# Kernel optimization log

Hardware: AMD Instinct MI355X
Metric: run time of the kernel (lower is better)

Reference implementation:

```python
"""Hybrid decoder trunk: DEPTH layers, each a parallel-branch token-mixing sub-layer followed by a squared-ReLU MLP sub-layer.

Token-mixing sub-layer (Griffin-style parallel merge):
  h = adaLN(RMSNorm(x), c)
  z = h @ W_in   (one combined projection; columns partitioned among the GLA heads, DSA heads,
                  DSA indexer and the two branch gates)
  y_gla = GLA(z)   chunked gated linear attention, 4 heads, output width D_MODEL
  y_dsa = DSA(z)   lightning-indexer top-k sparse attention over gathered MLA-style latent keys,
                   16 heads, T5 relative bias, output width D_MODEL
  x = x + gate1(c) * ((sigmoid(g_gla) * y_gla + sigmoid(g_dsa) * y_dsa) @ W_out)
Channel sub-layer: x = x + gate2(c) * (relu(adaLN(RMSNorm(x), c) @ W1)^2 @ W2)
Final RMSNorm.

Inputs: x (BATCH, SEQ, D_MODEL), c (BATCH, D_MODEL), per-layer weights stacked on a leading DEPTH axis,
one T5 relative-bias table (REL_BUCKETS, DSA_HEADS) shared by all layers.
Output: (BATCH, SEQ, D_MODEL).
"""
import math
import jax, jax.numpy as jnp
from jax import lax

D_MODEL = 2048
BATCH = 2
SEQ = 4096
DEPTH = 2

GLA_HEADS = 4
GLA_HEAD_K = D_MODEL // (2 * GLA_HEADS)
GLA_HEAD_V = D_MODEL // GLA_HEADS
GLA_GATE_RANK = 16
GLA_GATE_NORMALIZER = 16.0
GLA_CHUNK = 64
GLA_QK_W = GLA_HEADS * GLA_HEAD_K
GLA_V_W = GLA_HEADS * GLA_HEAD_V

DSA_HEADS = 16
DSA_HEAD_DIM = D_MODEL // DSA_HEADS
DSA_LATENT = 256
DSA_TOPK = 256
DSA_Q_BLOCK = 128
IDX_HEADS = 16
IDX_DIM = 64
DSA_Q_W = DSA_HEADS * DSA_LATENT

REL_BUCKETS = 32
REL_MAX_DIST = 128

D_FF = 4 * D_MODEL
N_MOD = 6
EPS = 1e-6

IN_SIZES = (GLA_QK_W, GLA_QK_W, GLA_V_W, GLA_GATE_RANK, GLA_V_W,
            DSA_Q_W, DSA_LATENT, IDX_HEADS * IDX_DIM, IDX_DIM, IDX_HEADS,
            D_MODEL, D_MODEL)
N_IN = sum(IN_SIZES)


def rms_norm(x, g):
    xf = x.astype(jnp.float32)
    y = xf * lax.rsqrt(jnp.mean(xf * xf, axis=-1, keepdims=True) + EPS)
    return (y * g.astype(jnp.float32)).astype(x.dtype)


def split_cols(z):
    parts, off = [], 0
    for s in IN_SIZES:
        parts.append(z[..., off:off + s])
        off += s
    return parts


def rel_bucket(dist):
    """T5 unidirectional bucket of a non-negative distance t - s (int32)."""
    max_exact = REL_BUCKETS // 2
    d = jnp.maximum(dist, 0)
    df = jnp.maximum(d, 1).astype(jnp.float32)
    large = max_exact + (jnp.log(df / max_exact) / math.log(REL_MAX_DIST / max_exact)
                         * (REL_BUCKETS - max_exact)).astype(jnp.int32)
    large = jnp.minimum(large, REL_BUCKETS - 1)
    return jnp.where(d < max_exact, d, large)


def gla_branch(q, k, v, a_low, r, w_a2, b_a, g_norm):
    """Chunked gated linear attention. q,k: (B,S,GLA_QK_W); v,r: (B,S,GLA_V_W). Returns (B,S,GLA_V_W)."""
    B, S, _ = q.shape
    H, dk, dv, C = GLA_HEADS, GLA_HEAD_K, GLA_HEAD_V, GLA_CHUNK
    n = S // C
    f32 = jnp.float32
    qf = q.reshape(B, S, H, dk).astype(f32) * (dk ** -0.5)
    kf = k.reshape(B, S, H, dk).astype(f32)
    vf = v.reshape(B, S, H, dv).astype(f32)
    g = jax.nn.log_sigmoid((a_low @ w_a2 + b_a).astype(f32)) / GLA_GATE_NORMALIZER
    g = g.reshape(B, S, H, dk)

    def to_chunks(t):
        return t.reshape(B, n, C, H, t.shape[-1]).transpose(1, 0, 3, 2, 4)

    tril = jnp.tril(jnp.ones((C, C), dtype=bool))

    def step(state, inp):
        qc, kc, vc, gc = inp
        b = jnp.cumsum(gc, axis=2)
        o_inter = jnp.einsum('bhcd,bhde->bhce', qc * jnp.exp(b), state)
        diff = b[:, :, :, None, :] - b[:, :, None, :, :]
        decay = jnp.exp(jnp.where(tril[:, :, None], diff, -jnp.inf))
        attn = jnp.sum(qc[:, :, :, None, :] * kc[:, :, None, :, :] * decay, axis=-1)
        o = o_inter + jnp.einsum('bhij,bhje->bhie', attn, vc)
        b_last = b[:, :, -1:, :]
        state = (jnp.exp(b_last[:, :, 0, :])[..., None] * state
                 + jnp.einsum('bhcd,bhce->bhde', kc * jnp.exp(b_last - b), vc))
        return state, o

    state0 = jnp.zeros((B, H, dk, dv), f32)
    _, o = lax.scan(step, state0, (to_chunks(qf), to_chunks(kf), to_chunks(vf), to_chunks(g)))
    o = o.transpose(1, 0, 3, 2, 4).reshape(B, S, H, dv)
    o = o * lax.rsqrt(jnp.mean(o * o, axis=-1, keepdims=True) + EPS) * g_norm.astype(f32)
    o = o.reshape(B, S, GLA_V_W) * jax.nn.silu(r.astype(f32))
    return o.astype(q.dtype)


def dsa_branch(q_lat, kv_lat, iq, ik, iw, kv_g, w_uv, rel_bias):
    """Indexer-selected sparse attention. q_lat: (B,S,H*L); kv_lat: (B,S,L); iq: (B,S,Hi*Di);
    ik: (B,S,Di); iw: (B,S,Hi). Returns (B,S,DSA_HEADS*DSA_HEAD_DIM)."""
    B, S, _ = q_lat.shape
    k_sel = min(DSA_TOPK, S // 4)
    nb = S // DSA_Q_BLOCK
    f32 = jnp.float32
    kv = rms_norm(kv_lat, kv_g)
    q4 = q_lat.reshape(B, S, DSA_HEADS, DSA_LATENT)
    iq4 = iq.reshape(B, S, IDX_HEADS, IDX_DIM)
    kpos = jnp.arange(S, dtype=jnp.int32)

    def blocks(t):
        return t.reshape(B, nb, DSA_Q_BLOCK, *t.shape[2:]).swapaxes(0, 1)

    def one_block(inp):
        qb, iqb, iwb, start = inp
        qpos = start + jnp.arange(DSA_Q_BLOCK, dtype=jnp.int32)
        idx_logits = jax.nn.relu(jnp.einsum('bqhd,bkd->bqhk', iqb, ik).astype(f32) * (IDX_DIM ** -0.5))
        score = jnp.einsum('bqh,bqhk->bqk', iwb.astype(f32) * (IDX_HEADS ** -0.5), idx_logits)
        score = jnp.where(kpos[None, None, :] <= qpos[None, :, None], score, -jnp.inf)
        _, idx = lax.top_k(score, k_sel)
        sel = jax.vmap(lambda kvb, ib: kvb[ib])(kv, idx)
        rel = qpos[None, :, None] - idx
        bias = jnp.moveaxis(rel_bias[rel_bucket(rel)], -1, 2)
        logits = (jnp.einsum('bqhl,bqkl->bqhk', qb, sel).astype(f32) * (DSA_LATENT ** -0.5)
                  + bias.astype(f32))
        valid = (rel >= 0)[:, :, None, :]
        probs = jax.nn.softmax(jnp.where(valid, logits, -jnp.inf), axis=-1).astype(sel.dtype)
        o_lat = jnp.einsum('bqhk,bqkl->bqhl', probs, sel)
        o = jnp.einsum('bqhl,hld->bqhd', o_lat, w_uv)
        return o.reshape(B, DSA_Q_BLOCK, DSA_HEADS * DSA_HEAD_DIM)

    starts = jnp.arange(nb, dtype=jnp.int32) * DSA_Q_BLOCK
    out = lax.map(one_block, (blocks(q4), blocks(iq4), blocks(iw), starts))
    return out.swapaxes(0, 1).reshape(B, S, DSA_HEADS * DSA_HEAD_DIM)


def setup_inputs(seed: int = 0) -> dict:
    key = jax.random.key(seed)
    ks = jax.random.split(key, 17)
    f32 = jnp.float32
    D = D_MODEL
    nrm = lambda k, shape, s: jax.random.normal(k, shape, f32) * s
    return {
        "x": nrm(ks[0], (BATCH, SEQ, D), 1.0),
        "c": nrm(ks[1], (BATCH, D), 1.0),
        "w_mod": nrm(ks[2], (DEPTH, D, N_MOD * D), 0.5 * D ** -0.5),
        "b_mod": nrm(ks[3], (DEPTH, N_MOD * D), 0.02),
        "norm1_g": 1.0 + nrm(ks[4], (DEPTH, D), 0.02),
        "w_in": nrm(ks[5], (DEPTH, D, N_IN), D ** -0.5),
        "w_gate_up": nrm(ks[6], (DEPTH, GLA_GATE_RANK, GLA_QK_W), GLA_GATE_RANK ** -0.5),
        "b_gate": nrm(ks[7], (DEPTH, GLA_QK_W), 0.1),
        "gla_norm_g": 1.0 + nrm(ks[8], (DEPTH, GLA_HEAD_V), 0.02),
        "kv_norm_g": 1.0 + nrm(ks[9], (DEPTH, DSA_LATENT), 0.02),
        "w_uv": nrm(ks[10], (DEPTH, DSA_HEADS, DSA_LATENT, DSA_HEAD_DIM), DSA_LATENT ** -0.5),
        "w_out": nrm(ks[11], (DEPTH, D, D), D ** -0.5),
        "norm2_g": 1.0 + nrm(ks[12], (DEPTH, D), 0.02),
        "w_ff1": nrm(ks[13], (DEPTH, D, D_FF), D ** -0.5),
        "w_ff2": nrm(ks[14], (DEPTH, D_FF, D), D_FF ** -0.5),
        "rel_bias": nrm(ks[15], (REL_BUCKETS, DSA_HEADS), 0.5),
        "final_g": 1.0 + nrm(ks[16], (D,), 0.02),
    }


def reference(x, c, w_mod, b_mod, norm1_g, w_in, w_gate_up, b_gate, gla_norm_g, kv_norm_g,
              w_uv, w_out, norm2_g, w_ff1, w_ff2, rel_bias, final_g):
    c_act = jax.nn.silu(c)
    for l in range(DEPTH):
        mod = c_act @ w_mod[l] + b_mod[l]
        sh1, sc1, gt1, sh2, sc2, gt2 = [m[:, None, :] for m in jnp.split(mod, N_MOD, axis=-1)]

        h = rms_norm(x, norm1_g[l]) * (1.0 + sc1) + sh1
        (q_g, k_g, v_g, a_low, r_g, q_lat, kv_lat, iq, ik, iw,
         g_gla, g_dsa) = split_cols(h @ w_in[l])
        y_gla = gla_branch(q_g, k_g, v_g, a_low, r_g, w_gate_up[l], b_gate[l], gla_norm_g[l])
        y_dsa = dsa_branch(q_lat, kv_lat, iq, ik, iw, kv_norm_g[l], w_uv[l], rel_bias)
        merged = jax.nn.sigmoid(g_gla) * y_gla + jax.nn.sigmoid(g_dsa) * y_dsa
        x = x + gt1 * (merged @ w_out[l])

        h = rms_norm(x, norm2_g[l]) * (1.0 + sc2) + sh2
        u = jnp.square(jax.nn.relu(h @ w_ff1[l]))
        x = x + gt2 * (u @ w_ff2[l])
    return rms_norm(x, final_g)
```

## Files before the change

kernel.hip:

```cpp
#include <hip/hip_runtime.h>
#include <hip/hip_cooperative_groups.h>
#include <cstdio>
#include <cstdint>
namespace cg = cooperative_groups;
#ifndef MK_SINGLE
#define MK_SINGLE 1
#endif
__device__ __forceinline__ int TIDX() { int t = threadIdx.x; asm volatile("" : "+v"(t)); return t; }
__device__ __forceinline__ int BIDX() { int t = blockIdx.x; asm volatile("" : "+s"(t)); return t; }
namespace pg8 {
#define PG8_LAS __attribute__((address_space(3)))
typedef unsigned short bf16_t;
typedef short bf16x8 __attribute__((ext_vector_type(8)));
typedef float f32x4 __attribute__((ext_vector_type(4)));
typedef unsigned u32x4 __attribute__((ext_vector_type(4)));
constexpr int BM = 256, BK = 64, HALF = 128, HTB = HALF * BK * 2  , STAGE_BYTES = 8 * HTB, NXCD = 8, WGM = 8;

__host__ __device__ __forceinline__ int lds_byte(int r, int c) { const int st = (r >> 4) * 2 + (c >> 5), rr = r & 15, cc = c & 31, ob = rr * 64 + cc * 2; return st * 1024 + (ob ^ (((ob >> 9) & 1) << 5)); }
__host__ __device__ __forceinline__ void stage_rc(int b, int& R, int& C) { const int st = b / 1024, sb = b % 1024, swz = sb ^ (((sb >> 9) & 1) << 5); R = (st >> 1) * 16 + swz / 64; C = (st & 1) * 32 + (swz % 64) / 2; }
__host__ __device__ __forceinline__ int perm32(int rho) { const int n = rho >> 4, i = rho & 15; return 8 * (i >> 2) + 4 * n + (i & 3); }

struct Unit { int pm, pn; };
struct Gemm { const bf16_t* A; const bf16_t* Bt; int M, N, K; };

// ... 387 lines not shown
    const bf16_t* Z = (const bf16_t*)(p.ws + WS_Z);
    float* AL = (float*)smem;
    float* TOT = (float*)(smem + 4096);
    bf16_t* KST = (bf16_t*)(smem + 6144);
    bf16_t* QS = (bf16_t*)(smem + 43008);
    bf16_t* KI = (bf16_t*)(smem + 76800);
    bf16_t* VT = (bf16_t*)(smem + 43008);
    bf16_t* QT = (bf16_t*)(p.ws + WS_QT) + ((size_t)(b * 4 + h) * SEQ + c * 64) * 256; bf16_t* AM = (bf16_t*)(p.ws + WS_AM); bf16_t* VTG = (bf16_t*)(p.ws + WS_VT) + (size_t)u * 32768; float* DEC = (float*)(p.ws + WS_DEC); bf16_t* UT = (bf16_t*)(p.ws + WS_UT);
    for (int i = tid; i < 1024; i += 512) AL[i] = bf2f(Z[(size_t)(t0 + (i >> 4)) * NINP + ZA + (i & 15)]);
#pragma unroll
    for (int k = 0; k < 4; ++k) { const int i = tid + 512 * k, row = i >> 5, ch = i & 31; const bf16_t* zr = Z + (size_t)(t0 + row) * NINP + h * 256 + ch * 8;
        *(u32x4*)(QS + row * 264 + ch * 8) = *(const u32x4*)(zr + ZQ); *(u32x4*)(KI + row * 264 + ch * 8) = *(const u32x4*)(zr + ZK); }
    const int d = tid & 255, half = tid >> 8;
    float w[16];
#pragma unroll
    for (int r = 0; r < 16; ++r) w[r] = p.w_gate_up[((size_t)l * 16 + r) * 1024 + h * 256 + d];
    const float bias = p.b_gate[l * 1024 + h * 256 + d];
    __syncthreads();
    float g[32];
    {   float sum = 0.f;
#pragma unroll
        for (int pl = 0; pl < 32; ++pl) { const int pos = half * 32 + pl; float x = bias;
#pragma unroll
            for (int r = 0; r < 16; ++r) x += AL[pos * 16 + r] * w[r];
            g[pl] = logsig_fast(x) * (1.f / 16.f); sum += g[pl]; }
        TOT[half * 256 + d] = sum; }
    __syncthreads();
    {   const float blast = TOT[d] + TOT[256 + d], eb = __expf(blast); float run = half ? TOT[d] : 0.f;
#pragma unroll
        for (int p8 = 0; p8 < 4; ++p8) { unsigned ks[8];
#pragma unroll
            for (int e = 0; e < 8; ++e) { const int pl = p8 * 8 + e, pos = half * 32 + pl;
                run += g[pl];
                const float er = __expf(run), ier = __builtin_amdgcn_rcpf(er);
                const float qv = bf2f(QS[pos * 264 + d]), kv = bf2f(KI[pos * 264 + d]);
                QS[pos * 264 + d] = (bf16_t)f2bf(qv * 0.0625f * er);
                KI[pos * 264 + d] = (bf16_t)f2bf(kv * ier);
                ks[e] = f2bf(kv * (eb * ier)); }
            u32x4 o; o.x = ks[0] | (ks[1] << 16); o.y = ks[2] | (ks[3] << 16); o.z = ks[4] | (ks[5] << 16); o.w = ks[6] | (ks[7] << 16);
            *(u32x4*)(KST + d * 72 + half * 32 + p8 * 8) = o; }
        if (half == 0) DEC[u * 256 + d] = eb; }
    __syncthreads();
#pragma unroll
    for (int k = 0; k < 4; ++k) { const int i = tid + 512 * k, row = i >> 5, ch = i & 31; *(u32x4*)(QT + row * 256 + ch * 8) = *(const u32x4*)(QS + row * 264 + ch * 8); }
#pragma unroll
    for (int tt = 0; tt < 2; ++tt) { const int id = wave * 2 + tt, it = id >> 2, jt = id & 3; f32x4 acc = {0.f, 0.f, 0.f, 0.f};
        if (jt <= it) {
#pragma unroll
            for (int s = 0; s < 8; ++s) { const bf16x8 a = *(const bf16x8*)(QS + (it * 16 + fr) * 264 + 32 * s + 8 * fq), bb = *(const bf16x8*)(KI + (jt * 16 + fr) * 264 + 32 * s + 8 * fq);
                acc = MFMA16(a, bb, acc); } }
#pragma unroll
        for (int r = 0; r < 4; ++r) { const int i = it * 16 + 4 * fq + r, j = jt * 16 + fr; AM[(size_t)u * 4096 + i * 64 + j] = (bf16_t)f2bf(j <= i ? acc[r] : 0.f); } }
    __syncthreads();
    {   u32x4 vr[8];
#pragma unroll
        for (int it = 0; it < 8; ++it) vr[it] = *(const u32x4*)(Z + (size_t)(t0 + lane) * NINP + ZV + h * 512 + (wave * 8 + it) * 8);
#pragma unroll
        for (int it = 0; it < 8; ++it) { const int dv0 = (wave * 8 + it) * 8;
#pragma unroll
            for (int e = 0; e < 4; ++e) { VT[(dv0 + 2 * e) * 72 + lane] = (bf16_t)(vr[it][e] & 0xffffu); VT[(dv0 + 2 * e + 1) * 72 + lane] = (bf16_t)(vr[it][e] >> 16); } } }
    __syncthreads();
#pragma unroll
    for (int k = 0; k < 8; ++k) { const int i = tid + 512 * k, dv = i >> 3, pc = i & 7; *(u32x4*)(VTG + dv * 64 + pc * 8) = *(const u32x4*)(VT + dv * 72 + pc * 8); }
    {   bf16x8 bfr[4][2];
#pragma unroll
        for (int nt = 0; nt < 4; ++nt)
#pragma unroll
            for (int s = 0; s < 2; ++s) bfr[nt][s] = *(const bf16x8*)(VT + (wave * 64 + nt * 16 + fr) * 72 + 32 * s + 8 * fq);
#pragma unroll 4
        for (int mt = 0; mt < 16; ++mt) { const bf16x8 a0 = *(const bf16x8*)(KST + (mt * 16 + fr) * 72 + 8 * fq), a1 = *(const bf16x8*)(KST + (mt * 16 + fr) * 72 + 32 + 8 * fq);
#pragma unroll
            for (int nt = 0; nt < 4; ++nt) { f32x4 acc = {0.f, 0.f, 0.f, 0.f}; acc = MFMA16(a0, bfr[nt][0], acc); acc = MFMA16(a1, bfr[nt][1], acc);
                u32x2 o; o.x = pk2(acc[0], acc[1]); o.y = pk2(acc[2], acc[3]);
                *(u32x2*)(UT + (size_t)u * 131072 + (size_t)(wave * 64 + nt * 16 + fr) * 256 + mt * 16 + 4 * fq) = o; } } }
    __syncthreads();
}

__device__ __forceinline__ void phase_gla_scan(const Params& p) {
    bf16_t* UT = (bf16_t*)(p.ws + WS_UT); const float* DEC = (const float*)(p.ws + WS_DEC);
    for (int gid = BIDX() * 512 + TIDX(); gid < 131072; gid += gridDim.x * 512) {
        const int bh = gid >> 14, b = bh >> 2, h = bh & 3, e = (gid & 16383) * 8, d0 = e & 255;
        float s[8];
#pragma unroll
        for (int i = 0; i < 8; ++i) s[i] = 0.f;
        for (int c4 = 0; c4 < 64; c4 += 4) { u32x4 uu[4]; f32x4 da[4], db[4];
#pragma unroll
            for (int k = 0; k < 4; ++k) { const int u = (b * 64 + c4 + k) * 4 + h; uu[k] = *(const u32x4*)(UT + (size_t)u * 131072 + e); da[k] = *(const f32x4*)(DEC + u * 256 + d0); db[k] = *(const f32x4*)(DEC + u * 256 + d0 + 4); }
#pragma unroll
            for (int k = 0; k < 4; ++k) { const int u = (b * 64 + c4 + k) * 4 + h;
                u32x4 o; o.x = pk2(s[0], s[1]); o.y = pk2(s[2], s[3]); o.z = pk2(s[4], s[5]); o.w = pk2(s[6], s[7]);
                *(u32x4*)(UT + (size_t)u * 131072 + e) = o;
                s[0] = da[k][0] * s[0] + bf2f(uu[k][0] & 0xffffu); s[1] = da[k][1] * s[1] + bf2f(uu[k][0] >> 16);
                s[2] = da[k][2] * s[2] + bf2f(uu[k][1] & 0xffffu); s[3] = da[k][3] * s[3] + bf2f(uu[k][1] >> 16);
                s[4] = db[k][0] * s[4] + bf2f(uu[k][2] & 0xffffu); s[5] = db[k][1] * s[5] + bf2f(uu[k][2] >> 16);
                s[6] = db[k][2] * s[6] + bf2f(uu[k][3] & 0xffffu); s[7] = db[k][3] * s[7] + bf2f(uu[k][3] >> 16); } }
    }
}

__device__ __forceinline__ void gla3_unit(const Params& p, int l, int u, unsigned char* smem) {
    const int tid = TIDX(), lane = tid & 63, wave = tid >> 6, fr = lane & 15, fq = lane >> 4;
    const int b = u >> 8, c = (u >> 2) & 63, h = u & 3, t0 = b * SEQ + c * 64;
    const bf16_t* Z = (const bf16_t*)(p.ws + WS_Z);
    bf16_t* QS = (bf16_t*)smem;
    bf16_t* AS = (bf16_t*)(smem + 33792);
    float* RED = (float*)(smem + 43008);
    float* RSTD = (float*)(smem + 45056);
    const bf16_t* QT = (const bf16_t*)(p.ws + WS_QT) + ((size_t)(b * 4 + h) * SEQ + c * 64) * 256; const bf16_t* AM = (const bf16_t*)(p.ws + WS_AM) + (size_t)u * 4096;
    const bf16_t* VTG = (const bf16_t*)(p.ws + WS_VT) + (size_t)u * 32768; const bf16_t* ST = (const bf16_t*)(p.ws + WS_UT) + (size_t)u * 131072; bf16_t* MRG = (bf16_t*)(p.ws + WS_MRG);
#pragma unroll
    for (int k = 0; k < 4; ++k) { const int i = tid + 512 * k, row = i >> 5, ch = i & 31; *(u32x4*)(QS + row * 264 + ch * 8) = *(const u32x4*)(QT + row * 256 + ch * 8); }
    { const int row = tid >> 3, ch = tid & 7; *(u32x4*)(AS + row * 72 + ch * 8) = *(const u32x4*)(AM + row * 64 + ch * 8); }
    __syncthreads();
    const int dv0 = wave * 64;
    f32x4 acc[4][4];
#pragma unroll
    for (int mt = 0; mt < 4; ++mt)
#pragma unroll
        for (int nt = 0; nt < 4; ++nt) acc[mt][nt] = (f32x4){0.f, 0.f, 0.f, 0.f};
#pragma unroll
    for (int s = 0; s < 8; ++s) { bf16x8 a[4], bb[4];
#pragma unroll
        for (int mt = 0; mt < 4; ++mt) a[mt] = *(const bf16x8*)(QS + (mt * 16 + fr) * 264 + 32 * s + 8 * fq);
#pragma unroll
        for (int nt = 0; nt < 4; ++nt) bb[nt] = *(const bf16x8*)(ST + (size_t)(dv0 + nt * 16 + fr) * 256 + 32 * s + 8 * fq);
#pragma unroll
        for (int mt = 0; mt < 4; ++mt)
#pragma unroll
            for (int nt = 0; nt < 4; ++nt) acc[mt][nt] = MFMA16(a[mt], bb[nt], acc[mt][nt]); }
#pragma unroll
    for (int s = 0; s < 2; ++s) { bf16x8 a[4], bb[4];
#pragma unroll
        for (int mt = 0; mt < 4; ++mt) a[mt] = *(const bf16x8*)(AS + (mt * 16 + fr) * 72 + 32 * s + 8 * fq);
#pragma unroll
        for (int nt = 0; nt < 4; ++nt) bb[nt] = *(const bf16x8*)(VTG + (dv0 + nt * 16 + fr) * 64 + 32 * s + 8 * fq);
#pragma unroll
        for (int mt = 0; mt < 4; ++mt)
#pragma unroll
            for (int nt = 0; nt < 4; ++nt) acc[mt][nt] = MFMA16(a[mt], bb[nt], acc[mt][nt]); }
#pragma unroll
    for (int mt = 0; mt < 4; ++mt)
#pragma unroll
        for (int r = 0; r < 4; ++r) { float ss = 0.f;
#pragma unroll
            for (int nt = 0; nt < 4; ++nt) ss += acc[mt][nt][r] * acc[mt][nt][r];
            ss += __shfl_xor(ss, 1); ss += __shfl_xor(ss, 2); ss += __shfl_xor(ss, 4); ss += __shfl_xor(ss, 8);
            if (fr == 0) RED[wave * 64 + mt * 16 + 4 * fq + r] = ss; }
    __syncthreads();
    if (tid < 64) { float t = 0.f;
#pragma unroll
        for (int w8 = 0; w8 < 8; ++w8) t += RED[w8 * 64 + tid];
        RSTD[tid] = rsqrtf(t * (1.f / 512.f) + EPS); }
    __syncthreads();
    const float* gn = p.gla_norm_g + l * 512;
#pragma unroll
    for (int mt = 0; mt < 4; ++mt)
#pragma unroll
        for (int r = 0; r < 4; ++r) { const int i = mt * 16 + 4 * fq + r; const float rs = RSTD[i]; const size_t t = (size_t)(t0 + i);
#pragma unroll
            for (int nt = 0; nt < 4; ++nt) { const int dv = dv0 + nt * 16 + fr, col = h * 512 + dv;
                const float rv = bf2f(Z[t * NINP + ZR + col]), gv = bf2f(Z[t * NINP + ZGG + col]);
                acc[mt][nt][r] = acc[mt][nt][r] * rs * gn[dv] * (rv * sigmoidf_(rv)) * sigmoidf_(gv); } }
#pragma unroll
    for (int mt = 0; mt < 4; ++mt)
#pragma unroll
        for (int r = 0; r < 4; ++r) { const size_t t = (size_t)(t0 + mt * 16 + 4 * fq + r);
#pragma unroll
            for (int nt = 0; nt < 4; ++nt) MRG[t * DM + h * 512 + dv0 + nt * 16 + fr] = (bf16_t)f2bf(acc[mt][nt][r]); }
    __syncthreads();
}

__device__ __forceinline__ void phase_kvnorm(const Params& p, int l) {
    const int lane = TIDX() & 63, wave = TIDX() >> 6;
    const bf16_t* Z = (const bf16_t*)(p.ws + WS_Z); bf16_t* KVN = (bf16_t*)(p.ws + WS_KVN);
    const f32x4 gv = *(const f32x4*)(p.kv_norm_g + l * 256 + lane * 4);
    for (int row = BIDX() * 8 + wave; row < NT; row += gridDim.x * 8) {
        const u32x2 raw = *(const u32x2*)(Z + (size_t)row * NINP + ZKV + lane * 4);
        const float v0 = bf2f(raw.x & 0xffffu), v1 = bf2f(raw.x >> 16), v2 = bf2f(raw.y & 0xffffu), v3 = bf2f(raw.y >> 16);
        const float rstd = rsqrtf(wave_sum((v0 * v0 + v1 * v1) + (v2 * v2 + v3 * v3)) * (1.f / 256.f) + EPS);
        u32x2 o; o.x = pk2(v0 * rstd * gv[0], v1 * rstd * gv[1]); o.y = pk2(v2 * rstd * gv[2], v3 * rstd * gv[3]);
        *(u32x2*)(KVN + (size_t)row * 256 + lane * 4) = o;
    }
}
__device__ __forceinline__ void score_unit(const Params& p, int u) {
    const int lane = TIDX() & 63, wave = TIDX() >> 6, fr = lane & 15, fq = lane >> 4;
    const int b = u / 528, i = u % 528; int qt = 0; while ((qt + 1) * (qt + 2) / 2 <= i) ++qt; const int kt = i - qt * (qt + 1) / 2;
    const bf16_t* Z = (const bf16_t*)(p.ws + WS_Z); float* SC = (float*)(p.ws + WS_SC);
    const size_t tq = (size_t)b * SEQ + qt * 128 + wave * 16 + fr, tk0 = (size_t)b * SEQ + kt * 128;
    bf16x8 ak[8][2];
#pragma unroll
    for (int m = 0; m < 8; ++m)
#pragma unroll
        for (int s = 0; s < 2; ++s) ak[m][s] = *(const bf16x8*)(Z + (tk0 + m * 16 + fr) * NINP + ZIK + 32 * s + 8 * fq);
    f32x4 sc[8];
#pragma unroll
    for (int m = 0; m < 8; ++m) sc[m] = (f32x4){0.f, 0.f, 0.f, 0.f};
    const bf16_t* zq = Z + tq * NINP + ZIQ + 8 * fq; const bf16_t* zw = Z + tq * NINP + ZIW;
    bf16x8 nb0 = *(const bf16x8*)(zq), nb1 = *(const bf16x8*)(zq + 32); unsigned nw = zw[0];
#pragma unroll 1
    for (int hh = 0; hh < 16; ++hh) {
        const bf16x8 b0 = nb0, b1 = nb1; const float wgt = bf2f(nw) * (0.25f * 0.125f);
        const int hn = hh < 15 ? hh + 1 : 15;
        nb0 = *(const bf16x8*)(zq + hn * 64); nb1 = *(const bf16x8*)(zq + hn * 64 + 32); nw = zw[hn];
#pragma unroll
        for (int m = 0; m < 8; ++m) { f32x4 acc = {0.f, 0.f, 0.f, 0.f}; acc = MFMA16(ak[m][0], b0, acc); acc = MFMA16(ak[m][1], b1, acc);
#pragma unroll
            for (int r = 0; r < 4; ++r) sc[m][r] += wgt * fmaxf(acc[r], 0.f); }
    }
#pragma unroll
    for (int m = 0; m < 8; ++m) *(f32x4*)(SC + tq * SEQ + kt * 128 + m * 16 + 4 * fq) = sc[m];
}
template <int NJ> __device__ __forceinline__ void topk_row(const float* __restrict__ row, int nv, int* __restrict__ out, int lane) {
    unsigned key[NJ];
#pragma unroll
    for (int j = 0; j < NJ; ++j) { const int e = j * 64 + lane; const int ec = e < nv ? e : nv - 1; const unsigned uu = __builtin_bit_cast(unsigned, row[ec]);
        const unsigned k = (uu & 0x80000000u) ? ~uu : (uu | 0x80000000u); key[j] = e < nv ? k : 0u; }
    unsigned thr = 0u;
#pragma unroll 1
    for (int bit = 31; bit >= 0; --bit) { const unsigned cand = thr | (1u << bit); int cnt = 0;
#pragma unroll
        for (int j = 0; j < NJ; ++j) cnt += __popcll(__ballot(key[j] >= cand));
        if (cnt >= 256) thr = cand; }
    int cgt = 0;
#pragma unroll
    for (int j = 0; j < NJ; ++j) cgt += __popcll(__ballot(key[j] > thr));
    const int need = 256 - cgt; int base = 0, eqb = 0;
    const unsigned long long lt = (1ull << lane) - 1ull;
#pragma unroll
    for (int j = 0; j < NJ; ++j) { const bool gt = key[j] > thr, eq = key[j] == thr; const unsigned long long meq = __ballot(eq);
        const bool sel = gt || (eq && (eqb + __popcll(meq & lt)) < need); const unsigned long long ms = __ballot(sel);
        if (sel) out[base + __popcll(ms & lt)] = j * 64 + lane;
        base += __popcll(ms); eqb += __popcll(meq); }
}
__device__ __forceinline__ void phase_topk(const Params& p) {
    const int lane = TIDX() & 63, wave = TIDX() >> 6;
    const float* SC = (const float*)(p.ws + WS_SC); int* IDX = (int*)(p.ws + WS_IDX);
    for (int k = BIDX() * 8 + wave; k < 4096; k += gridDim.x * 8) {
        const int b = k >> 11, tb0 = k & 2047;
        for (int hf = 0; hf < 2; ++hf) {
            const int tb = hf ? 4095 - tb0 : tb0, t = b * SEQ + tb, nv = tb + 1; int* out = IDX + (size_t)t * 256;
            if (nv <= 256) { for (int q = lane; q < 256; q += 64) out[q] = q < nv ? q : -1; continue; }
            const float* row = SC + (size_t)t * SEQ; const int nj = (nv + 63) >> 6;
            if (nj <= 16) topk_row<16>(row, nv, out, lane);
            else if (nj <= 32) topk_row<32>(row, nv, out, lane);
            else if (nj <= 48) topk_row<48>(row, nv, out, lane);
            else topk_row<64>(row, nv, out, lane);
        }
    }
}
__device__ __forceinline__ s16x4 tr_read(const unsigned char* pl) {
    typedef short v4i16_t __attribute__((ext_vector_type(4)));
    return __builtin_bit_cast(s16x4, __builtin_amdgcn_ds_read_tr16_b64_v4i16((LAS v4i16_t*)(pl)));
}
__device__ __forceinline__ int rel_bucket(int rel) {
    if (rel < 16) return rel;
    const int v = 16 + (int)(log2f((float)rel * 0.0625f) * (16.f / 3.f));
    return v < 31 ? v : 31;
}
__device__ __forceinline__ void phase_attn(const Params& p, unsigned char* smem) {
    const int tid = TIDX(), lane = tid & 63, wave = tid >> 6, fr = lane & 15, fq = lane >> 4;
    const bf16_t* Z = (const bf16_t*)(p.ws + WS_Z); const bf16_t* KVN = (const bf16_t*)(p.ws + WS_KVN); const int* IDX = (const int*)(p.ws + WS_IDX); bf16_t* OLAT = (bf16_t*)(p.ws + WS_SC);
    float* BT = (float*)(smem + 135168);
    BT[tid] = p.rel_bias[tid];
    __syncthreads();
    unsigned char* kvl = smem + wave * 16896;
    const int q4 = (lane & 15) >> 2, p4 = lane & 3;
    for (int t = BIDX() * 8 + wave; t < NT; t += gridDim.x * 8) {
        const int tb = t & (SEQ - 1), nsel = tb + 1 < 256 ? tb + 1 : 256, nch = (nsel + 31) >> 5; const size_t bbase = (size_t)(t - tb);
        bf16x8 qf[8];
#pragma unroll
        for (int s = 0; s < 8; ++s) qf[s] = *(const bf16x8*)(Z + (size_t)t * NINP + ZQL + fr * 256 + 32 * s + 8 * fq);
        f32x4 O[16];
#pragma unroll
        for (int c = 0; c < 16; ++c) O[c] = (f32x4){0.f, 0.f, 0.f, 0.f};
        float m_run = -__builtin_inff(), l_run = 0.f;
        int idxr[4];
#pragma unroll
        for (int k = 0; k < 4; ++k) idxr[k] = IDX[(size_t)t * 256 + k * 64 + lane];
        u32x4 pre[16];
#pragma unroll
        for (int r = 0; r < 16; ++r) { int ridx = __shfl(idxr[0], 2 * r + (lane >> 5)); ridx = ridx < 0 ? 0 : ridx; pre[r] = *(const u32x4*)(KVN + (bbase + ridx) * 256 + (lane & 31) * 8); }
#pragma unroll 1
        for (int ch = 0; ch < nch; ++ch) {
            const int k2 = ch >> 1; const int cur = k2 == 0 ? idxr[0] : (k2 == 1 ? idxr[1] : (k2 == 2 ? idxr[2] : idxr[3]));
            const int myidx = __shfl(cur, (ch & 1) * 32 + (lane & 31));
            LDS_WAIT();
#pragma unroll
            for (int r = 0; r < 16; ++r) *(u32x4*)(kvl + (2 * r + (lane >> 5)) * 528 + (lane & 31) * 16) = pre[r];
            if (ch + 1 < nch) { const int k3 = (ch + 1) >> 1; const int nxt = k3 == 0 ? idxr[0] : (k3 == 1 ? idxr[1] : (k3 == 2 ? idxr[2] : idxr[3]));
#pragma unroll
                for (int r = 0; r < 16; ++r) { int ridx = __shfl(nxt, ((ch + 1) & 1) * 32 + 2 * r + (lane >> 5)); ridx = ridx < 0 ? 0 : ridx; pre[r] = *(const u32x4*)(KVN + (bbase + ridx) * 256 + (lane & 31) * 8); } }
            LDS_WAIT();
            f32x4 s0 = {0.f, 0.f, 0.f, 0.f}, s1 = {0.f, 0.f, 0.f, 0.f};
#pragma unroll
            for (int s = 0; s < 8; ++s) { const bf16x8 a0 = *(const bf16x8*)(kvl + fr * 528 + (4 * s + fq) * 16), a1 = *(const bf16x8*)(kvl + (16 + fr) * 528 + (4 * s + fq) * 16);
                s0 = MFMA16(a0, qf[s], s0); s1 = MFMA16(a1, qf[s], s1); }
            float lg0[4], lg1[4]; float cmax = -__builtin_inff();
#pragma unroll
            for (int r = 0; r < 4; ++r) { const int i0 = __shfl(myidx, 4 * fq + r), i1 = __shfl(myidx, 16 + 4 * fq + r);
                lg0[r] = i0 >= 0 ? s0[r] * 0.0625f + BT[rel_bucket(tb - i0) * 16 + fr] : -__builtin_inff();
                lg1[r] = i1 >= 0 ? s1[r] * 0.0625f + BT[rel_bucket(tb - i1) * 16 + fr] : -__builtin_inff();
                cmax = fmaxf(cmax, fmaxf(lg0[r], lg1[r])); }
            cmax = fmaxf(cmax, __shfl_xor(cmax, 16)); cmax = fmaxf(cmax, __shfl_xor(cmax, 32));
            const float m_new = fmaxf(m_run, cmax), alpha = __expf(m_run - m_new);
            float ps = 0.f; float pp[8];
#pragma unroll
            for (int r = 0; r < 4; ++r) { pp[r] = __expf(lg0[r] - m_new); pp[4 + r] = __expf(lg1[r] - m_new); ps += pp[r] + pp[4 + r]; }
            l_run = l_run * alpha + ps; m_run = m_new;
            u32x4 pw; pw.x = pk2(pp[0], pp[1]); pw.y = pk2(pp[2], pp[3]); pw.z = pk2(pp[4], pp[5]); pw.w = pk2(pp[6], pp[7]);
            const bf16x8 pb = __builtin_bit_cast(bf16x8, pw);
#pragma unroll
            for (int c = 0; c < 16; ++c) {
                const s16x4 v0 = tr_read(kvl + (4 * fq + q4) * 528 + 32 * c + 8 * p4), v1 = tr_read(kvl + (16 + 4 * fq + q4) * 528 + 32 * c + 8 * p4);
                bf16x8 af; af[0] = v0[0]; af[1] = v0[1]; af[2] = v0[2]; af[3] = v0[3]; af[4] = v1[0]; af[5] = v1[1]; af[6] = v1[2]; af[7] = v1[3];
                O[c] = MFMA16(af, pb, O[c] * alpha); }
        }
        float lt = l_run; lt += __shfl_xor(lt, 16); lt += __shfl_xor(lt, 32);
        const float inv = 1.f / lt;
#pragma unroll
        for (int c = 0; c < 16; ++c) { u32x2 o; o.x = pk2(O[c][0] * inv, O[c][1] * inv); o.y = pk2(O[c][2] * inv, O[c][3] * inv);
            *(u32x2*)(OLAT + (size_t)t * 4096 + fr * 256 + 16 * c + 4 * fq) = o; }
    }
}
__device__ __forceinline__ void upproj_unit(const Params& p, int u) {
    const int lane = TIDX() & 63, wave = TIDX() >> 6, fr = lane & 15, fq = lane >> 4;
    const int tt = u >> 4, hh = u & 15;
    const bf16_t* Z = (const bf16_t*)(p.ws + WS_Z); const bf16_t* OLAT = (const bf16_t*)(p.ws + WS_SC); const bf16_t* WuvT = (const bf16_t*)(p.ws + WS_WUV) + (size_t)hh * 128 * 256; bf16_t* MRG = (bf16_t*)(p.ws + WS_MRG);
    const size_t t = (size_t)tt * 128 + wave * 16 + fr;
    bf16x8 of[8];
#pragma unroll
    for (int s = 0; s < 8; ++s) of[s] = *(const bf16x8*)(OLAT + t * 4096 + hh * 256 + 32 * s + 8 * fq);
    u32x2 gr[8], mr[8];
#pragma unroll
    for (int j = 0; j < 8; ++j) { const int col = hh * 128 + 16 * j + 4 * fq; gr[j] = *(const u32x2*)(Z + t * NINP + ZGD + col); mr[j] = *(const u32x2*)(MRG + t * DM + col); }
    f32x4 acc[8];
#pragma unroll
    for (int j = 0; j < 8; ++j) { acc[j] = (f32x4){0.f, 0.f, 0.f, 0.f};
#pragma unroll
        for (int s = 0; s < 8; ++s) { const bf16x8 wf = *(const bf16x8*)(WuvT + (size_t)(16 * j + fr) * 256 + 32 * s + 8 * fq); acc[j] = MFMA16(wf, of[s], acc[j]); } }
#pragma unroll
    for (int j = 0; j < 8; ++j) { const int col = hh * 128 + 16 * j + 4 * fq;
        const float o0 = bf2f(mr[j].x & 0xffffu) + sigmoidf_(bf2f(gr[j].x & 0xffffu)) * acc[j][0], o1 = bf2f(mr[j].x >> 16) + sigmoidf_(bf2f(gr[j].x >> 16)) * acc[j][1];
        const float o2 = bf2f(mr[j].y & 0xffffu) + sigmoidf_(bf2f(gr[j].y & 0xffffu)) * acc[j][2], o3 = bf2f(mr[j].y >> 16) + sigmoidf_(bf2f(gr[j].y >> 16)) * acc[j][3];
        u32x2 o; o.x = pk2(o0, o1); o.y = pk2(o2, o3); *(u32x2*)(MRG + t * DM + col) = o; }
}

__device__ __forceinline__ void gemm_store(unsigned char* smem, const bf16_t* A, const bf16_t* Bt, int N, int K, bf16_t* O, int act) {
    pg8::Gemm g; g.A = A; g.Bt = Bt; g.M = NT; g.N = N; g.K = K;
    pg8::StaticOrder S; S.init(NT, N, (int)gridDim.x, (int)BIDX());
    if (act) { EpiStoreBf16<1> E; E.O = O; E.ldc = N; pg8::gemm_phase<EpiStoreBf16<1>, pg8::StaticOrder, true, true>((PG8_LAS unsigned char*)smem, g, S, E); }
    else { EpiStoreBf16<0> E; E.O = O; E.ldc = N; pg8::gemm_phase<EpiStoreBf16<0>, pg8::StaticOrder, true, true>((PG8_LAS unsigned char*)smem, g, S, E); }
}
__device__ __forceinline__ void gemm_resid(unsigned char* smem, const bf16_t* A, const bf16_t* Bt, int K, const float* base, float* out, const float* gate) {
    pg8::Gemm g; g.A = A; g.Bt = Bt; g.M = NT; g.N = DM; g.K = K;
    pg8::StaticOrder S; S.init(NT, DM, (int)gridDim.x, (int)BIDX());
    EpiResidual E; E.base = base; E.out = out; E.gate = gate;
    pg8::gemm_phase<EpiResidual, pg8::StaticOrder, true, true>((PG8_LAS unsigned char*)smem, g, S, E);
}

#ifndef PROBE_REP
#define PROBE_REP 0
#endif
#define NREP(bit) (1 + ((PROBE_REP >> (bit)) & 1))
__global__ void __launch_bounds__(512) mega(Params p) {
    extern __shared__ __attribute__((aligned(16))) unsigned char smem[];
    cg::grid_group grid = cg::this_grid();
    volatile LAS unsigned* xst = (volatile LAS unsigned*)((LAS unsigned char*)smem + LDS_BYTES - 16);
    if (threadIdx.x == 0) { xst[0] = 0u; xst[1] = 0u; }
    __syncthreads();
    const XcdBarrier xb = xcd_barrier_post((unsigned*)(p.ws + WS_BAR), xst);
    const float* MOD = (const float*)(p.ws + WS_MOD);
    bf16_t* H = (bf16_t*)(p.ws + WS_H); bf16_t* Zb = (bf16_t*)(p.ws + WS_Z); bf16_t* MRG = (bf16_t*)(p.ws + WS_MRG); bf16_t* HID = (bf16_t*)(p.ws + WS_UT);
    const bf16_t* WinT = (const bf16_t*)(p.ws + WS_WIN); const bf16_t* WoutT = (const bf16_t*)(p.ws + WS_WOUT); const bf16_t* W1T = (const bf16_t*)(p.ws + WS_W1); const bf16_t* W2T = (const bf16_t*)(p.ws + WS_W2);
    for (int ph = p.ph_lo; ph < p.ph_hi; ++ph) {
        if (ph == 0) { for (int rep = 0; rep < NREP(8); ++rep) { phase_modp(p, smem); phase_convert(p, 0, smem); } }
        else if (ph == 1) phase_modreduce(p);
        else if (ph == NPH - 1) phase_final(p.out, p.final_g, p.out);
        else {
            const int l = (ph - 2) / 10, s = (ph - 2) % 10; const float* mod = MOD + (size_t)l * 2 * NMOD;
            if (s == 0) { if (l == 1) phase_convert(p, 1, smem); for (int rep = 0; rep < NREP(7); ++rep) phase_norm(l == 0 ? p.x : p.out, p.norm1_g + l * DM, mod + 0, mod + 2048, H); }
            else if (s == 1) { for (int rep = 0; rep < NREP(0); ++rep) gemm_store(smem, H, WinT, NINP, DM, Zb, 0); }
            else if (s == 2) { for (int rep = 0; rep < NREP(2); ++rep) for (int u = BIDX(); u < 512; u += gridDim.x) gla1_unit(p, l, u, smem); for (int rep = 0; rep < NREP(3); ++rep) { phase_kvnorm(p, l); for (int u = BIDX(); u < 1056; u += gridDim.x) score_unit(p, u); } }
            else if (s == 3) { phase_gla_scan(p); for (int rep = 0; rep < NREP(4); ++rep) phase_topk(p); }
            else if (s == 4) { for (int rep = 0; rep < NREP(5); ++rep) for (int u = BIDX(); u < 512; u += gridDim.x) gla3_unit(p, l, u, smem); for (int rep = 0; rep < NREP(6); ++rep) { __syncthreads(); phase_attn(p, smem); } }
            else if (s == 5) { for (int u = BIDX(); u < 1024; u += gridDim.x) upproj_unit(p, u); }
            else if (s == 6) gemm_resid(smem, MRG, WoutT, DM, l == 0 ? p.x : p.out, p.out, mod + 4096);
            else if (s == 7) phase_norm(p.out, p.norm2_g + l * DM, mod + 6144, mod + 8192, H);
            else if (s == 8) { for (int rep = 0; rep < NREP(1); ++rep) gemm_store(smem, H, W1T, DFF, DM, HID, 1); }
            else gemm_resid(smem, HID, W2T, DFF, p.out, p.out, mod + 10240);
        }
        if (ph + 1 < p.ph_hi) { if (ph == 0) grid.sync(); else xcd_barrier(xb); }
    }
}

extern "C" void kernel_launch(void* const* d_in, const int* in_sizes, int n_in, void* d_out, int out_size, void* d_ws, size_t ws_size, hipStream_t stream) {
    static int grid = 0;
    if (grid == 0) {
        if (n_in != 17 || out_size != NT * DM || ws_size < WS_END + 16384) { fprintf(stderr, "kernel_launch: unexpected shapes (n_in %d out %d ws %zu need %zu)\n", n_in, out_size, ws_size, (size_t)WS_END); grid = -1; return; }
        if (hipFuncSetAttribute((const void*)mega, hipFuncAttributeMaxDynamicSharedMemorySize, LDS_BYTES) != hipSuccess) { fprintf(stderr, "kernel_launch: hipFuncSetAttribute failed\n"); grid = -1; return; }
        int dev = 0, cus = 0, per_cu = 0;
        hipGetDevice(&dev); hipDeviceGetAttribute(&cus, hipDeviceAttributeMultiprocessorCount, dev);
        hipOccupancyMaxActiveBlocksPerMultiprocessor(&per_cu, (const void*)mega, 512, LDS_BYTES);
        if (per_cu < 1) { fprintf(stderr, "kernel_launch: occupancy query says %d blocks per CU\n", per_cu); }
        (void)hipGetLastError();
        grid = cus > 0 ? cus : 256;
    }
    if (grid < 0) return;
    if (hipMemsetAsync((unsigned char*)d_ws + WS_BAR, 0, XCD_BAR_WORDS * 4, stream) != hipSuccess) { fprintf(stderr, "kernel_launch: memset failed\n"); return; }
    Params p{};
    const float** pp = (const float**)&p;
    for (int i = 0; i < 17; ++i) pp[i] = (const float*)d_in[i];
    p.out = (float*)d_out; p.ws = (unsigned char*)d_ws;
#if MK_SINGLE
    p.ph_lo = 0; p.ph_hi = NPH;
    void* args[] = {&p};
    hipError_t e = hipLaunchCooperativeKernel((const void*)mega, dim3(grid), dim3(512), args, LDS_BYTES, stream);
    if (e != hipSuccess) fprintf(stderr, "cooperative launch failed: %s (grid %d)\n", hipGetErrorString(e), grid);
#else
    for (int ph = 0; ph < NPH; ++ph) { p.ph_lo = ph; p.ph_hi = ph + 1; hipLaunchKernelGGL(mega, dim3(grid), dim3(512), LDS_BYTES, stream, p); }
#endif
}
```

Before: 3.748 ms.

## Rework GLA epilogue, indexer scores, LDS top-k and bound-based softmax in DSA

```diff
diff --git a/kernel.hip b/kernel.hip
--- a/kernel.hip
+++ b/kernel.hip
@@ -563,20 +563,25 @@
         RSTD[tid] = rsqrtf(t * (1.f / 512.f) + EPS); }
     __syncthreads();
     const float* gn = p.gla_norm_g + l * 512;
+    bf16_t* OS = (bf16_t*)(smem + 46080);
 #pragma unroll
     for (int mt = 0; mt < 4; ++mt)
 #pragma unroll
-        for (int r = 0; r < 4; ++r) { const int i = mt * 16 + 4 * fq + r; const float rs = RSTD[i]; const size_t t = (size_t)(t0 + i);
-#pragma unroll
-            for (int nt = 0; nt < 4; ++nt) { const int dv = dv0 + nt * 16 + fr, col = h * 512 + dv;
-                const float rv = bf2f(Z[t * NINP + ZR + col]), gv = bf2f(Z[t * NINP + ZGG + col]);
-                acc[mt][nt][r] = acc[mt][nt][r] * rs * gn[dv] * (rv * sigmoidf_(rv)) * sigmoidf_(gv); } }
-#pragma unroll
-    for (int mt = 0; mt < 4; ++mt)
-#pragma unroll
-        for (int r = 0; r < 4; ++r) { const size_t t = (size_t)(t0 + mt * 16 + 4 * fq + r);
-#pragma unroll
-            for (int nt = 0; nt < 4; ++nt) MRG[t * DM + h * 512 + dv0 + nt * 16 + fr] = (bf16_t)f2bf(acc[mt][nt][r]); }
+        for (int r = 0; r < 4; ++r) { const int i = mt * 16 + 4 * fq + r; const float rs = RSTD[i];
+#pragma unroll
+            for (int nt = 0; nt < 4; ++nt) OS[i * 520 + dv0 + nt * 16 + fr] = (bf16_t)f2bf(acc[mt][nt][r] * rs); }
+    __syncthreads();
+#pragma unroll
+    for (int k = 0; k < 8; ++k) { const int i = tid + 512 * k, row = i >> 6, col = (i & 63) * 8; const size_t t = (size_t)(t0 + row);
+        const u32x4 ov = *(const u32x4*)(OS + row * 520 + col), rv = *(const u32x4*)(Z + t * NINP + ZR + h * 512 + col), gv = *(const u32x4*)(Z + t * NINP + ZGG + h * 512 + col);
+        const f32x4 g0 = *(const f32x4*)(gn + col), g1 = *(const f32x4*)(gn + col + 4);
+        u32x4 o;
+#pragma unroll
+        for (int e = 0; e < 4; ++e) { const float r0 = bf2f(rv[e] & 0xffffu), r1 = bf2f(rv[e] >> 16), q0 = bf2f(gv[e] & 0xffffu), q1 = bf2f(gv[e] >> 16);
+            const float gg0 = e < 2 ? g0[2 * e] : g1[2 * e - 4], gg1 = e < 2 ? g0[2 * e + 1] : g1[2 * e - 3];
+            const float y0 = bf2f(ov[e] & 0xffffu) * gg0 * (r0 * sigmoidf_(r0)) * sigmoidf_(q0), y1 = bf2f(ov[e] >> 16) * gg1 * (r1 * sigmoidf_(r1)) * sigmoidf_(q1);
+            o[e] = pk2(y0, y1); }
+        *(u32x4*)(MRG + t * DM + h * 512 + col) = o; }
     __syncthreads();
 }
 
@@ -592,69 +597,77 @@
         *(u32x2*)(KVN + (size_t)row * 256 + lane * 4) = o;
     }
 }
-__device__ __forceinline__ void score_unit(const Params& p, int u) {
+__device__ __forceinline__ void phase_scores(const Params& p) {
     const int lane = TIDX() & 63, wave = TIDX() >> 6, fr = lane & 15, fq = lane >> 4;
-    const int b = u / 528, i = u % 528; int qt = 0; while ((qt + 1) * (qt + 2) / 2 <= i) ++qt; const int kt = i - qt * (qt + 1) / 2;
     const bf16_t* Z = (const bf16_t*)(p.ws + WS_Z); float* SC = (float*)(p.ws + WS_SC);
-    const size_t tq = (size_t)b * SEQ + qt * 128 + wave * 16 + fr, tk0 = (size_t)b * SEQ + kt * 128;
-    bf16x8 ak[8][2];
-#pragma unroll
-    for (int m = 0; m < 8; ++m)
-#pragma unroll
-        for (int s = 0; s < 2; ++s) ak[m][s] = *(const bf16x8*)(Z + (tk0 + m * 16 + fr) * NINP + ZIK + 32 * s + 8 * fq);
-    f32x4 sc[8];
-#pragma unroll
-    for (int m = 0; m < 8; ++m) sc[m] = (f32x4){0.f, 0.f, 0.f, 0.f};
-    const bf16_t* zq = Z + tq * NINP + ZIQ + 8 * fq; const bf16_t* zw = Z + tq * NINP + ZIW;
-    bf16x8 nb0 = *(const bf16x8*)(zq), nb1 = *(const bf16x8*)(zq + 32); unsigned nw = zw[0];
+    for (int u = BIDX(); u < 1056; u += gridDim.x) {
+        const int b = u / 528, i = u % 528; int qt = 0; while ((qt + 1) * (qt + 2) / 2 <= i) ++qt; const int kt = i - qt * (qt + 1) / 2;
+        const size_t tq = (size_t)b * SEQ + qt * 128 + wave * 16 + fr, tk0 = (size_t)b * SEQ + kt * 128;
+        const bf16_t* zk = Z + (tk0 + fr) * NINP + ZIK + 8 * fq;
+        f32x4 sc[8];
+#pragma unroll
+        for (int m = 0; m < 8; ++m) sc[m] = (f32x4){0.f, 0.f, 0.f, 0.f};
 #pragma unroll 1
-    for (int hh = 0; hh < 16; ++hh) {
-        const bf16x8 b0 = nb0, b1 = nb1; const float wgt = bf2f(nw) * (0.25f * 0.125f);
-        const int hn = hh < 15 ? hh + 1 : 15;
-        nb0 = *(const bf16x8*)(zq + hn * 64); nb1 = *(const bf16x8*)(zq + hn * 64 + 32); nw = zw[hn];
-#pragma unroll
-        for (int m = 0; m < 8; ++m) { f32x4 acc = {0.f, 0.f, 0.f, 0.f}; acc = MFMA16(ak[m][0], b0, acc); acc = MFMA16(ak[m][1], b1, acc);
-#pragma unroll
-            for (int r = 0; r < 4; ++r) sc[m][r] += wgt * fmaxf(acc[r], 0.f); }
-    }
-#pragma unroll
-    for (int m = 0; m < 8; ++m) *(f32x4*)(SC + tq * SEQ + kt * 128 + m * 16 + 4 * fq) = sc[m];
-}
-template <int NJ> __device__ __forceinline__ void topk_row(const float* __restrict__ row, int nv, int* __restrict__ out, int lane) {
-    unsigned key[NJ];
-#pragma unroll
-    for (int j = 0; j < NJ; ++j) { const int e = j * 64 + lane; const int ec = e < nv ? e : nv - 1; const unsigned uu = __builtin_bit_cast(unsigned, row[ec]);
-        const unsigned k = (uu & 0x80000000u) ? ~uu : (uu | 0x80000000u); key[j] = e < nv ? k : 0u; }
-    unsigned thr = 0u;
-#pragma unroll 1
-    for (int bit = 31; bit >= 0; --bit) { const unsigned cand = thr | (1u << bit); int cnt = 0;
-#pragma unroll
-        for (int j = 0; j < NJ; ++j) cnt += __popcll(__ballot(key[j] >= cand));
-        if (cnt >= 256) thr = cand; }
-    int cgt = 0;
-#pragma unroll
-    for (int j = 0; j < NJ; ++j) cgt += __popcll(__ballot(key[j] > thr));
-    const int need = 256 - cgt; int base = 0, eqb = 0;
-    const unsigned long long lt = (1ull << lane) - 1ull;
-#pragma unroll
-    for (int j = 0; j < NJ; ++j) { const bool gt = key[j] > thr, eq = key[j] == thr; const unsigned long long meq = __ballot(eq);
-        const bool sel = gt || (eq && (eqb + __popcll(meq & lt)) < need); const unsigned long long ms = __ballot(sel);
-        if (sel) out[base + __popcll(ms & lt)] = j * 64 + lane;
-        base += __popcll(ms); eqb += __popcll(meq); }
-}
-__device__ __forceinline__ void phase_topk(const Params& p) {
+        for (int hf = 0; hf < 2; ++hf) {
+            const bf16_t* zq = Z + tq * NINP + ZIQ + hf * 512 + 8 * fq;
+            bf16x8 iq[8][2]; float wg[8];
+#pragma unroll
+            for (int hh = 0; hh < 8; ++hh) { iq[hh][0] = *(const bf16x8*)(zq + hh * 64); iq[hh][1] = *(const bf16x8*)(zq + hh * 64 + 32); }
+            const u32x4 w0 = *(const u32x4*)(Z + tq * NINP + ZIW + hf * 8);
+#pragma unroll
+            for (int e = 0; e < 4; ++e) { wg[2 * e] = bf2f(w0[e] & 0xffffu) * (0.25f * 0.125f); wg[2 * e + 1] = bf2f(w0[e] >> 16) * (0.25f * 0.125f); }
+            bf16x8 n0 = *(const bf16x8*)(zk), n1 = *(const bf16x8*)(zk + 32);
+#pragma unroll
+            for (int m = 0; m < 8; ++m) {
+                const bf16x8 a0 = n0, a1 = n1;
+                if (m < 7) { n0 = *(const bf16x8*)(zk + (size_t)(m + 1) * 16 * NINP); n1 = *(const bf16x8*)(zk + (size_t)(m + 1) * 16 * NINP + 32); }
+#pragma unroll
+                for (int hh = 0; hh < 8; ++hh) { f32x4 acc = {0.f, 0.f, 0.f, 0.f}; acc = MFMA16(a0, iq[hh][0], acc); acc = MFMA16(a1, iq[hh][1], acc);
+#pragma unroll
+                    for (int r = 0; r < 4; ++r) sc[m][r] += wg[hh] * __builtin_amdgcn_fmed3f(acc[r], 0.f, __builtin_inff()); }
+            }
+        }
+#pragma unroll
+        for (int m = 0; m < 8; ++m) *(f32x4*)(SC + tq * SEQ + kt * 128 + m * 16 + 4 * fq) = sc[m];
+    }
+}
+__device__ __forceinline__ unsigned f2key(unsigned uu) { return (uu & 0x80000000u) ? ~uu : (uu | 0x80000000u); }
+__device__ __forceinline__ void phase_topk(const Params& p, unsigned char* smem) {
     const int lane = TIDX() & 63, wave = TIDX() >> 6;
     const float* SC = (const float*)(p.ws + WS_SC); int* IDX = (int*)(p.ws + WS_IDX);
+    unsigned* kl = (unsigned*)(smem + wave * 16384);
+    const unsigned long long lt = (1ull << lane) - 1ull;
     for (int k = BIDX() * 8 + wave; k < 4096; k += gridDim.x * 8) {
         const int b = k >> 11, tb0 = k & 2047;
         for (int hf = 0; hf < 2; ++hf) {
             const int tb = hf ? 4095 - tb0 : tb0, t = b * SEQ + tb, nv = tb + 1; int* out = IDX + (size_t)t * 256;
             if (nv <= 256) { for (int q = lane; q < 256; q += 64) out[q] = q < nv ? q : -1; continue; }
-            const float* row = SC + (size_t)t * SEQ; const int nj = (nv + 63) >> 6;
-            if (nj <= 16) topk_row<16>(row, nv, out, lane);
-            else if (nj <= 32) topk_row<32>(row, nv, out, lane);
-            else if (nj <= 48) topk_row<48>(row, nv, out, lane);
-            else topk_row<64>(row, nv, out, lane);
+            const float* row = SC + (size_t)t * SEQ; const int ng = (nv + 255) >> 8;
+            LDS_WAIT();
+#pragma unroll 4
+            for (int g = 0; g < ng; ++g) { const int e0 = g * 256 + lane * 4; const u32x4 raw = *(const u32x4*)(row + e0); u32x4 kk;
+                kk.x = e0 + 0 < nv ? f2key(raw.x) : 0u; kk.y = e0 + 1 < nv ? f2key(raw.y) : 0u; kk.z = e0 + 2 < nv ? f2key(raw.z) : 0u; kk.w = e0 + 3 < nv ? f2key(raw.w) : 0u;
+                *(u32x4*)(kl + e0) = kk; }
+            LDS_WAIT();
+            unsigned thr = 0u;
+#pragma unroll 1
+            for (int bit = 31; bit >= 0; --bit) { const unsigned cand = thr | (1u << bit); int cnt = 0;
+#pragma unroll 4
+                for (int g = 0; g < ng; ++g) { const u32x4 kk = *(const u32x4*)(kl + g * 256 + lane * 4);
+                    cnt += __popcll(__ballot(kk.x >= cand)) + __popcll(__ballot(kk.y >= cand)) + __popcll(__ballot(kk.z >= cand)) + __popcll(__ballot(kk.w >= cand)); }
+                if (cnt >= 256) thr = cand; }
+            int cgt = 0;
+#pragma unroll 4
+            for (int g = 0; g < ng; ++g) { const u32x4 kk = *(const u32x4*)(kl + g * 256 + lane * 4);
+                cgt += __popcll(__ballot(kk.x > thr)) + __popcll(__ballot(kk.y > thr)) + __popcll(__ballot(kk.z > thr)) + __popcll(__ballot(kk.w > thr)); }
+            const int need = 256 - cgt; int base = 0, eqb = 0;
+#pragma unroll 1
+            for (int g = 0; g < ng; ++g) { const u32x4 kk = *(const u32x4*)(kl + g * 256 + lane * 4);
+#pragma unroll
+                for (int i = 0; i < 4; ++i) { const unsigned kv = kk[i]; const bool gt = kv > thr, eq = kv == thr; const unsigned long long meq = __ballot(eq);
+                    const bool sel = gt || (eq && (eqb + __popcll(meq & lt)) < need); const unsigned long long ms = __ballot(sel);
+                    if (sel) out[base + __popcll(ms & lt)] = g * 256 + lane * 4 + i;
+                    base += __popcll(ms); eqb += __popcll(meq); } }
         }
     }
 }
@@ -667,12 +680,27 @@
     const int v = 16 + (int)(log2f((float)rel * 0.0625f) * (16.f / 3.f));
     return v < 31 ? v : 31;
 }
-__device__ __forceinline__ void phase_attn(const Params& p, unsigned char* smem) {
+__device__ __forceinline__ void phase_attn(const Params& p, int l, unsigned char* smem) {
     const int tid = TIDX(), lane = tid & 63, wave = tid >> 6, fr = lane & 15, fq = lane >> 4;
     const bf16_t* Z = (const bf16_t*)(p.ws + WS_Z); const bf16_t* KVN = (const bf16_t*)(p.ws + WS_KVN); const int* IDX = (const int*)(p.ws + WS_IDX); bf16_t* OLAT = (bf16_t*)(p.ws + WS_SC);
     float* BT = (float*)(smem + 135168);
+    float* BM = (float*)(smem + 135168 + 2048);
+    float* GM = (float*)(smem + 135168 + 2048 + 64);
+    int* BK = (int*)(smem + 135168 + 2048 + 128);
     BT[tid] = p.rel_bias[tid];
-    __syncthreads();
+    if (tid < 129) BK[tid] = rel_bucket(tid);
+    { float gv = tid < 256 ? fabsf(p.kv_norm_g[l * 256 + tid]) : 0.f;
+#pragma unroll
+      for (int o = 1; o < 64; o <<= 1) gv = fmaxf(gv, __shfl_xor(gv, o));
+      if (lane == 0) GM[wave] = gv; }
+    __syncthreads();
+    if (tid < 16) { float m = BT[tid]; for (int bb = 1; bb < 32; ++bb) m = fmaxf(m, BT[bb * 16 + tid]); BM[tid] = m; }
+    __syncthreads();
+    float gmax = GM[0];
+#pragma unroll
+    for (int w8 = 1; w8 < 8; ++w8) gmax = fmaxf(gmax, GM[w8]);
+    gmax *= 1.02f;
+    const float bmax = BM[fr];
     unsigned char* kvl = smem + wave * 16896;
     const int q4 = (lane & 15) >> 2, p4 = lane & 3;
     for (int t = BIDX() * 8 + wave; t < NT; t += gridDim.x * 8) {
@@ -680,16 +708,23 @@
         bf16x8 qf[8];
 #pragma unroll
         for (int s = 0; s < 8; ++s) qf[s] = *(const bf16x8*)(Z + (size_t)t * NINP + ZQL + fr * 256 + 32 * s + 8 * fq);
-        f32x4 O[16];
-#pragma unroll
-        for (int c = 0; c < 16; ++c) O[c] = (f32x4){0.f, 0.f, 0.f, 0.f};
-        float m_run = -__builtin_inff(), l_run = 0.f;
         int idxr[4];
 #pragma unroll
         for (int k = 0; k < 4; ++k) idxr[k] = IDX[(size_t)t * 256 + k * 64 + lane];
         u32x4 pre[16];
 #pragma unroll
         for (int r = 0; r < 16; ++r) { int ridx = __shfl(idxr[0], 2 * r + (lane >> 5)); ridx = ridx < 0 ? 0 : ridx; pre[r] = *(const u32x4*)(KVN + (bbase + ridx) * 256 + (lane & 31) * 8); }
+        f32x4 O[16];
+#pragma unroll
+        for (int c = 0; c < 16; ++c) O[c] = (f32x4){0.f, 0.f, 0.f, 0.f};
+        float qn = 0.f;
+#pragma unroll
+        for (int s = 0; s < 8; ++s)
+#pragma unroll
+            for (int e = 0; e < 8; ++e) { const float qv = bf2f((unsigned)(unsigned short)qf[s][e]); qn += qv * qv; }
+        qn += __shfl_xor(qn, 16); qn += __shfl_xor(qn, 32);
+        const float mh = sqrtf(qn) * gmax + bmax;
+        float l_run = 0.f;
 #pragma unroll 1
         for (int ch = 0; ch < nch; ++ch) {
             const int k2 = ch >> 1; const int cur = k2 == 0 ? idxr[0] : (k2 == 1 ? idxr[1] : (k2 == 2 ? idxr[2] : idxr[3]));
@@ -705,25 +740,22 @@
 #pragma unroll
             for (int s = 0; s < 8; ++s) { const bf16x8 a0 = *(const bf16x8*)(kvl + fr * 528 + (4 * s + fq) * 16), a1 = *(const bf16x8*)(kvl + (16 + fr) * 528 + (4 * s + fq) * 16);
                 s0 = MFMA16(a0, qf[s], s0); s1 = MFMA16(a1, qf[s], s1); }
-            float lg0[4], lg1[4]; float cmax = -__builtin_inff();
+            float ps = 0.f; float pp[8];
 #pragma unroll
             for (int r = 0; r < 4; ++r) { const int i0 = __shfl(myidx, 4 * fq + r), i1 = __shfl(myidx, 16 + 4 * fq + r);
-                lg0[r] = i0 >= 0 ? s0[r] * 0.0625f + BT[rel_bucket(tb - i0) * 16 + fr] : -__builtin_inff();
-                lg1[r] = i1 >= 0 ? s1[r] * 0.0625f + BT[rel_bucket(tb - i1) * 16 + fr] : -__builtin_inff();
-                cmax = fmaxf(cmax, fmaxf(lg0[r], lg1[r])); }
-            cmax = fmaxf(cmax, __shfl_xor(cmax, 16)); cmax = fmaxf(cmax, __shfl_xor(cmax, 32));
-            const float m_new = fmaxf(m_run, cmax), alpha = __expf(m_run - m_new);
-            float ps = 0.f; float pp[8];
-#pragma unroll
-            for (int r = 0; r < 4; ++r) { pp[r] = __expf(lg0[r] - m_new); pp[4 + r] = __expf(lg1[r] - m_new); ps += pp[r] + pp[4 + r]; }
-            l_run = l_run * alpha + ps; m_run = m_new;
+                const int r0 = tb - i0 < 128 ? tb - i0 : 128, r1 = tb - i1 < 128 ? tb - i1 : 128;
+                pp[r] = i0 >= 0 ? __expf(s0[r] * 0.0625f + BT[BK[r0] * 16 + fr] - mh) : 0.f;
+                pp[4 + r] = i1 >= 0 ? __expf(s1[r] * 0.0625f + BT[BK[r1] * 16 + fr] - mh) : 0.f;
+                ps += pp[r] + pp[4 + r]; }
+            l_run += ps;
             u32x4 pw; pw.x = pk2(pp[0], pp[1]); pw.y = pk2(pp[2], pp[3]); pw.z = pk2(pp[4], pp[5]); pw.w = pk2(pp[6], pp[7]);
             const bf16x8 pb = __builtin_bit_cast(bf16x8, pw);
 #pragma unroll
             for (int c = 0; c < 16; ++c) {
                 const s16x4 v0 = tr_read(kvl + (4 * fq + q4) * 528 + 32 * c + 8 * p4), v1 = tr_read(kvl + (16 + 4 * fq + q4) * 528 + 32 * c + 8 * p4);
                 bf16x8 af; af[0] = v0[0]; af[1] = v0[1]; af[2] = v0[2]; af[3] = v0[3]; af[4] = v1[0]; af[5] = v1[1]; af[6] = v1[2]; af[7] = v1[3];
-                O[c] = MFMA16(af, pb, O[c] * alpha); }
+                O[c] = MFMA16(af, pb, O[c]);
+                if ((c & 3) == 3) __builtin_amdgcn_sched_barrier(0); }
         }
         float lt = l_run; lt += __shfl_xor(lt, 16); lt += __shfl_xor(lt, 32);
         const float inv = 1.f / lt;
@@ -790,9 +822,9 @@
             const int l = (ph - 2) / 10, s = (ph - 2) % 10; const float* mod = MOD + (size_t)l * 2 * NMOD;
             if (s == 0) { if (l == 1) phase_convert(p, 1, smem); for (int rep = 0; rep < NREP(7); ++rep) phase_norm(l == 0 ? p.x : p.out, p.norm1_g + l * DM, mod + 0, mod + 2048, H); }
             else if (s == 1) { for (int rep = 0; rep < NREP(0); ++rep) gemm_store(smem, H, WinT, NINP, DM, Zb, 0); }
-            else if (s == 2) { for (int rep = 0; rep < NREP(2); ++rep) for (int u = BIDX(); u < 512; u += gridDim.x) gla1_unit(p, l, u, smem); for (int rep = 0; rep < NREP(3); ++rep) { phase_kvnorm(p, l); for (int u = BIDX(); u < 1056; u += gridDim.x) score_unit(p, u); } }
-            else if (s == 3) { phase_gla_scan(p); for (int rep = 0; rep < NREP(4); ++rep) phase_topk(p); }
-            else if (s == 4) { for (int rep = 0; rep < NREP(5); ++rep) for (int u = BIDX(); u < 512; u += gridDim.x) gla3_unit(p, l, u, smem); for (int rep = 0; rep < NREP(6); ++rep) { __syncthreads(); phase_attn(p, smem); } }
+            else if (s == 2) { for (int rep = 0; rep < NREP(2); ++rep) for (int u = BIDX(); u < 512; u += gridDim.x) gla1_unit(p, l, u, smem); for (int rep = 0; rep < NREP(3); ++rep) { phase_kvnorm(p, l); phase_scores(p); } }
+            else if (s == 3) { phase_gla_scan(p); for (int rep = 0; rep < NREP(4); ++rep) phase_topk(p, smem); }
+            else if (s == 4) { for (int rep = 0; rep < NREP(5); ++rep) for (int u = BIDX(); u < 512; u += gridDim.x) gla3_unit(p, l, u, smem); for (int rep = 0; rep < NREP(6); ++rep) { __syncthreads(); phase_attn(p, l, smem); } }
             else if (s == 5) { for (int u = BIDX(); u < 1024; u += gridDim.x) upproj_unit(p, u); }
             else if (s == 6) gemm_resid(smem, MRG, WoutT, DM, l == 0 ? p.x : p.out, p.out, mod + 4096);
             else if (s == 7) phase_norm(p.out, p.norm2_g + l * DM, mod + 6144, mod + 8192, H);
```

New measurement: 3.672 ms. 1.02x faster.
